# Kernel optimization log

Hardware: AMD Instinct MI355X
Metric: run time of the kernel (lower is better)

Reference implementation:

```python
import jax, jax.numpy as jnp
from jax import lax

D_MODEL = 1024
BATCH = 8
SEQ = 2048
DEPTH = 4
DEC_BATCH = 128
DEC_SEQ = 4

D_A = D_MODEL
H_A = 8
G_A = D_A // H_A
CHUNK_A = 128
D_B = D_MODEL
H_B = 8
DK = D_B // H_B
DV = D_B // H_B
CONV_W = 4
CHUNK_B = 64
ALPHA_DN = (2 * DEPTH) ** 0.25
BETA_DN = (8 * DEPTH) ** -0.25
LN_EPS = 1e-5
NORM_EPS = 1e-6
SPLITS = [D_A, 2 * D_A, 3 * D_A, 3 * D_A + 3 * D_B, 3 * D_A + 4 * D_B,
          3 * D_A + 4 * D_B + H_B, 3 * D_A + 4 * D_B + 2 * H_B,
          3 * D_A + 4 * D_B + 2 * H_B + D_MODEL]
P_IN = 3 * D_A + 4 * D_B + 2 * H_B + 2 * D_MODEL


def _layernorm(x, g=None, b=None):
    xf = x.astype(jnp.float32)
    mu = jnp.mean(xf, axis=-1, keepdims=True)
    var = jnp.mean(jnp.square(xf - mu), axis=-1, keepdims=True)
    y = (xf - mu) * lax.rsqrt(var + LN_EPS)
    if g is not None:
        y = y * g.astype(jnp.float32) + b.astype(jnp.float32)
    return y


def _rmsnorm(x, g):
    xf = x.astype(jnp.float32)
    return xf * lax.rsqrt(jnp.mean(jnp.square(xf), -1, keepdims=True) + NORM_EPS) * g.astype(jnp.float32)


def _l2norm(x):
    xf = x.astype(jnp.float32)
    return xf * lax.rsqrt(jnp.sum(jnp.square(xf), -1, keepdims=True) + NORM_EPS)


def _chunk_gmlp(u, v, z, w_s, b_s, lnv_g, lnv_b):
    B, L, _ = v.shape
    vn = _layernorm(v, lnv_g, lnv_b)
    if L <= CHUNK_A:
        lc, n_chunk = L, 1
    else:
        lc, n_chunk = CHUNK_A, -(-L // CHUNK_A)
    lp = lc * n_chunk
    vp = jnp.pad(vn, ((0, 0), (0, lp - L), (0, 0))).reshape(B, n_chunk, lc, H_A, G_A)
    ws = jnp.tril(w_s[:, :lc, :lc].astype(jnp.float32))
    s = jnp.einsum('hts,bnshc->bnthc', ws, vp) + b_s[:, :lc].astype(jnp.float32).T[None, None, :, :, None]
    s = s.reshape(B, lp, D_A)[:, :L]
    y = u.astype(jnp.float32) * s * jax.nn.silu(z.astype(jnp.float32))
    start = ((L - 1) // CHUNK_A) * CHUNK_A
    return y, vn[:, start:]


def _short_conv(x, buf, w):
    L = x.shape[1]
    xp = jnp.concatenate([buf.astype(x.dtype), x], axis=1)
    y = w[0] * xp[:, 0:L]
    for j in range(1, CONV_W):
        y = y + w[j] * xp[:, j:j + L]
    return jax.nn.silu(y), xp[:, -(CONV_W - 1):]


def _gated_delta(q, k, v, g, beta, s0):
    f32 = jnp.float32
    q, k, v, g, beta = (t.astype(f32) for t in (q, k, v, g, beta))
    B, H, L, dk = q.shape
    dv = v.shape[-1]
    C = min(CHUNK_B, L)
    pad = (-L) % C
    if pad:
        p4 = ((0, 0), (0, 0), (0, pad), (0, 0))
        p3 = ((0, 0), (0, 0), (0, pad))
        q, k, v = jnp.pad(q, p4), jnp.pad(k, p4), jnp.pad(v, p4)
        g, beta = jnp.pad(g, p3), jnp.pad(beta, p3)
    N = (L + pad) // C
    q = q * (dk ** -0.5)
    q = q.reshape(B, H, N, C, dk)
    k = k.reshape(B, H, N, C, dk)
    v = v.reshape(B, H, N, C, dv)
    beta = beta.reshape(B, H, N, C)
    gc = jnp.cumsum(g.reshape(B, H, N, C), axis=-1)
    kb = k * beta[..., None]
    vb = v * beta[..., None]
    tril_incl = jnp.tril(jnp.ones((C, C), dtype=bool))
    strict = jnp.tril(jnp.ones((C, C), dtype=bool), -1)
    decay = jnp.exp(jnp.where(tril_incl, gc[..., :, None] - gc[..., None, :], -jnp.inf))
    a_mat = jnp.where(strict, jnp.einsum('bhnid,bhnjd->bhnij', kb, k) * decay, 0.0)
    lhs = a_mat + jnp.eye(C, dtype=f32)
    u = lax.linalg.triangular_solve(lhs, vb, left_side=True, lower=True, unit_diagonal=True)
    w = lax.linalg.triangular_solve(lhs, kb * jnp.exp(gc)[..., None], left_side=True, lower=True, unit_diagonal=True)
    qk = jnp.where(tril_incl, jnp.einsum('bhnid,bhnjd->bhnij', q, k) * decay, 0.0)

    def step(S, xs):
        q_n, k_n, u_n, w_n, qk_n, gc_n = xs
        v_new = u_n - jnp.einsum('bhck,bhkv->bhcv', w_n, S)
        o = (jnp.einsum('bhck,bhkv->bhcv', q_n * jnp.exp(gc_n)[..., None], S)
             + jnp.einsum('bhcs,bhsv->bhcv', qk_n, v_new))
        g_last = gc_n[..., -1:]
        S = (S * jnp.exp(g_last)[..., None]
             + jnp.einsum('bhck,bhcv->bhkv', k_n * jnp.exp(g_last - gc_n)[..., None], v_new))
        return S, o

    xs = tuple(jnp.moveaxis(t, 2, 0) for t in (q, k, u, w, qk, gc))
    s_fin, o = lax.scan(step, s0.astype(f32), xs)
    o = jnp.moveaxis(o, 0, 2).reshape(B, H, N * C, dv)[:, :, :L]
    return o, s_fin


def _layer(x, c, conv_buf, s0, w_ada, b_ada, w_in, w_s, b_s, lnv_g, lnv_b, conv_w,
           a_log, dt_bias, onorm_g, w_pa, w_pb, w_o, ln_g, ln_b):
    B, L, _ = x.shape
    mod = jax.nn.silu(c) @ w_ada + b_ada
    shift, scale, gate = jnp.split(mod, 3, axis=-1)
    h = _layernorm(x) * (1.0 + scale[:, None].astype(jnp.float32)) + shift[:, None].astype(jnp.float32)
    h = h.astype(x.dtype)
    p = h @ w_in
    u_a, v_a, z_a, qkv, z_b, b_raw, a_raw, ga, gb = jnp.split(p, SPLITS, axis=-1)
    y_a, v_rows = _chunk_gmlp(jax.nn.gelu(u_a), jax.nn.gelu(v_a), z_a, w_s, b_s, lnv_g, lnv_b)
    qkv_c, conv_new = _short_conv(qkv, conv_buf, conv_w)
    q, k, v = jnp.split(qkv_c, 3, axis=-1)
    q = _l2norm(q.reshape(B, L, H_B, DK))
    k = _l2norm(k.reshape(B, L, H_B, DK))
    v = v.reshape(B, L, H_B, DV)
    g = -jnp.exp(a_log.astype(jnp.float32)) * jax.nn.softplus(a_raw.astype(jnp.float32) + dt_bias.astype(jnp.float32))
    beta = jax.nn.sigmoid(b_raw.astype(jnp.float32))
    o, s_new = _gated_delta(q.transpose(0, 2, 1, 3), k.transpose(0, 2, 1, 3), v.transpose(0, 2, 1, 3),
                            g.transpose(0, 2, 1), beta.transpose(0, 2, 1), s0)
    o = _rmsnorm(o.transpose(0, 2, 1, 3), onorm_g).reshape(B, L, D_B)
    y_b = o * jax.nn.silu(z_b.astype(jnp.float32))
    m = (jax.nn.sigmoid(ga.astype(jnp.float32)) * (y_a.astype(x.dtype) @ w_pa)
         + jax.nn.sigmoid(gb.astype(jnp.float32)) * (y_b.astype(x.dtype) @ w_pb))
    out = m.astype(x.dtype) @ w_o
    x_new = _layernorm(ALPHA_DN * x.astype(jnp.float32) + gate[:, None].astype(jnp.float32) * out.astype(jnp.float32),
                       ln_g, ln_b).astype(x.dtype)
    return x_new, conv_new, s_new, v_rows


def setup_inputs(seed: int = 0) -> dict:
    key = jax.random.key(seed)
    ks = jax.random.split(key, 24)
    f32 = jnp.float32

    def nrm(k, shape, s):
        return jax.random.normal(k, shape, f32) * s

    return {
        "x_prompt": nrm(ks[0], (BATCH, SEQ, D_MODEL), 1.0),
        "x_sample": nrm(ks[1], (DEC_BATCH, DEC_SEQ, D_MODEL), 1.0),
        "state_conv": nrm(ks[2], (DEPTH, DEC_BATCH, CONV_W - 1, 3 * D_B), 1.0),
        "state_ssm": nrm(ks[3], (DEPTH, DEC_BATCH, H_B, DK, DV), DK ** -0.5),
        "c_prompt": nrm(ks[4], (BATCH, D_MODEL), 1.0),
        "c_sample": nrm(ks[5], (DEC_BATCH, D_MODEL), 1.0),
        "w_ada": nrm(ks[6], (DEPTH, D_MODEL, 3 * D_MODEL), 0.5 * D_MODEL ** -0.5),
        "b_ada": nrm(ks[7], (DEPTH, 3 * D_MODEL), 0.02),
        "w_in": nrm(ks[8], (DEPTH, D_MODEL, P_IN), D_MODEL ** -0.5),
        "w_s": nrm(ks[9], (DEPTH, H_A, CHUNK_A, CHUNK_A), CHUNK_A ** -0.5),
        "b_s": nrm(ks[10], (DEPTH, H_A, CHUNK_A), 0.02),
        "lnv_g": 1.0 + nrm(ks[11], (DEPTH, D_A), 0.02),
        "lnv_b": nrm(ks[12], (DEPTH, D_A), 0.02),
        "conv_w": nrm(ks[13], (DEPTH, CONV_W, 3 * D_B), CONV_W ** -0.5),
        "a_log": jnp.log(jax.random.uniform(ks[14], (DEPTH, H_B), f32, 1.0, 16.0)),
        "dt_bias": nrm(ks[15], (DEPTH, H_B), 0.1),
        "onorm_g": 1.0 + nrm(ks[16], (DEPTH, DV), 0.02),
        "w_pa": nrm(ks[17], (DEPTH, D_A, D_MODEL), BETA_DN * D_A ** -0.5),
        "w_pb": nrm(ks[18], (DEPTH, D_B, D_MODEL), BETA_DN * D_B ** -0.5),
        "w_o": nrm(ks[19], (DEPTH, D_MODEL, D_MODEL), BETA_DN * D_MODEL ** -0.5),
        "ln_g": 1.0 + nrm(ks[20], (DEPTH, D_MODEL), 0.02),
        "ln_b": nrm(ks[21], (DEPTH, D_MODEL), 0.02),
    }


def reference(x_prompt, x_sample, state_conv, state_ssm, c_prompt, c_sample, w_ada, b_ada, w_in,
              w_s, b_s, lnv_g, lnv_b, conv_w, a_log, dt_bias, onorm_g, w_pa, w_pb, w_o, ln_g, ln_b):
    xp, xs = x_prompt, x_sample
    bp = x_prompt.shape[0]
    conv_p, ssm_p, vrow_p, conv_s, ssm_s, vrow_s = [], [], [], [], [], []
    for l in range(DEPTH):
        wl = (w_ada[l], b_ada[l], w_in[l], w_s[l], b_s[l], lnv_g[l], lnv_b[l], conv_w[l],
              a_log[l], dt_bias[l], onorm_g[l], w_pa[l], w_pb[l], w_o[l], ln_g[l], ln_b[l])
        buf0 = jnp.zeros((bp, CONV_W - 1, 3 * D_B), x_prompt.dtype)
        s_zero = jnp.zeros((bp, H_B, DK, DV), jnp.float32)
        xp, cp, sp, vp = _layer(xp, c_prompt, buf0, s_zero, *wl)
        xs, cs, ss, vs = _layer(xs, c_sample, state_conv[l], state_ssm[l], *wl)
        conv_p.append(cp.astype(state_conv.dtype))
        ssm_p.append(sp.astype(state_ssm.dtype))
        vrow_p.append(vp.astype(x_prompt.dtype))
        conv_s.append(cs.astype(state_conv.dtype))
        ssm_s.append(ss.astype(state_ssm.dtype))
        vrow_s.append(vs.astype(x_sample.dtype))
    return (xp, xs, jnp.stack(conv_p), jnp.stack(ssm_p), jnp.stack(vrow_p),
            jnp.stack(conv_s), jnp.stack(ssm_s), jnp.stack(vrow_s))
```

## Files before the change

### kernel.hip

```cpp
#include <hip/hip_runtime.h>
#include <hip/hip_cooperative_groups.h>
#include <cstdio>
namespace cg = cooperative_groups;

typedef unsigned short bf16_t;
typedef short bf16x8 __attribute__((ext_vector_type(8)));
typedef float f32x4 __attribute__((ext_vector_type(4)));
typedef unsigned u32x4 __attribute__((ext_vector_type(4)));

constexpr int D = 1024;
constexpr int NB = 8, SEQ = 2048, DEPTH = 4, DBT = 128, DSQ = 4;
constexpr int TP = NB * SEQ;
constexpr int TS = DBT * DSQ;
constexpr int T = TP + TS;
constexpr int PIN = 9232;
constexpr int PC = 9216;
constexpr int NPAD = 9344;
constexpr int NROWB = NB + DBT;
constexpr float ALPHA_DN = 1.681792830507429f;
constexpr float LN_EPS = 1e-5f, NORM_EPS = 1e-6f;
constexpr int C_UA = 0, C_VA = 1024, C_ZA = 2048, C_Q = 3072, C_ZB = 6144, C_GA = 7168, C_GB = 8192;

constexpr size_t O_Y_P = 0, O_Y_S = 16777216, O_CONV_P = 17301504, O_SSM_P = 17596416, O_CV_P = 21790720,
                 O_CONV_S = 25985024, O_SSM_S = 30703616, O_CV_S = 97812480;
// ... 53 lines not shown
    const float y2 = x * (1.5957691216057308f + 0.0713548162726f * x * x);
    return x * __builtin_amdgcn_rcpf(1.f + __builtin_amdgcn_exp2f(-1.4426950408889634f * y2));
}
__device__ __forceinline__ float softplus_f(float x) { return fmaxf(x, 0.f) + log1pf(__expf(-fabsf(x))); }
__device__ __forceinline__ float wave_sum(float v) {
#pragma unroll
    for (int o = 32; o >= 1; o >>= 1) v += __shfl_xor(v, o);
    return v;
}
__device__ __forceinline__ f32x4 mfma16(bf16x8 a, bf16x8 b, f32x4 c) { return __builtin_amdgcn_mfma_f32_16x16x32_bf16(a, b, c, 0, 0, 0); }
template <class Tp> __device__ __forceinline__ Tp ldg_b(const void* base, unsigned boff) { return *(const Tp*)((const char*)base + boff); }
template <class Tp> __device__ __forceinline__ void stg_b(void* base, unsigned boff, Tp v) { *(Tp*)((char*)base + boff) = v; }
__host__ __device__ constexpr int perm32(int k) { return (k & ~31) | (((k >> 2) & 3) << 3) | (((k >> 4) & 1) << 2) | (k & 3); }
__device__ __forceinline__ int opaque_tid() { int t = threadIdx.x; asm volatile("" : "+v"(t)); return t; }
__device__ __forceinline__ int opaque_zero() { int z = 0; asm volatile("" : "+v"(z)); return z; }
__device__ __forceinline__ int cond_row(int row) { return row < TP ? (row >> 11) : (NB + ((row - TP) >> 2)); }

template <int WGM = 8>
__device__ __forceinline__ void tile_map(int L, int ntiles, int nM, int nN, int& tm, int& tn) {
    const int q = ntiles / 8, r = ntiles % 8, xcd = L % 8, off = L / 8;
    const int g = (xcd < r ? xcd * (q + 1) : r * (q + 1) + (xcd - r) * q) + off;
    const int nig = WGM * nN, gid = g / nig, fm = gid * WGM, gsz = (nM - fm) < WGM ? (nM - fm) : WGM;
    tm = fm + (g % nig) % gsz;
    tn = (g % nig) / gsz;
}

template <int MT>
__device__ __forceinline__ void gemm_core(const bf16_t* __restrict__ A, const bf16_t* __restrict__ B, const int K,
                                          f32x4 (&acc)[MT][4], char* smem, const int tid) {
    const int lane = tid & 63, wid = tid >> 6, wr = wid >> 1, wc = wid & 1;
    const int srow = tid >> 3, sseg = (tid & 7) ^ ((tid >> 3) & 7);
    const bf16_t* ag = A + (size_t)srow * K + sseg * 8;
    const bf16_t* bg = B + (size_t)srow * K + sseg * 8;
    const int nk = K >> 6;
#define STAGE(BUF, KT) do { char* d_ = smem + (BUF) * 2 * TILE_BYTES + tid * 16; \
        _Pragma("unroll") for (int i = 0; i < MT; ++i) __builtin_amdgcn_global_load_lds((const unsigned*)(ag + (size_t)(32 * i) * K + (KT) * 64), (__attribute__((address_space(3))) unsigned*)(d_ + i * 4096), 16, 0, 0); \
        _Pragma("unroll") for (int i = 0; i < 4; ++i) __builtin_amdgcn_global_load_lds((const unsigned*)(bg + (size_t)(32 * i) * K + (KT) * 64), (__attribute__((address_space(3))) unsigned*)(d_ + TILE_BYTES + i * 4096), 16, 0, 0); } while (0)
#define COMPUTE(BUF) do { const char* cur = smem + (BUF) * 2 * TILE_BYTES; _Pragma("unroll") for (int kk = 0; kk < 2; ++kk) { \
        bf16x8 af[MT], bfr[4]; const int ko = kk ? kx1 : kx0; \
        _Pragma("unroll") for (int m = 0; m < MT; ++m) af[m] = *(const bf16x8*)(cur + aoff + m * 16 * 128 + ko); \
        _Pragma("unroll") for (int n = 0; n < 4; ++n) bfr[n] = *(const bf16x8*)(cur + boff + n * 16 * 128 + ko); \
        _Pragma("unroll") for (int m = 0; m < MT; ++m) _Pragma("unroll") for (int n = 0; n < 4; ++n) acc[m][n] = mfma16(bfr[n], af[m], acc[m][n]); } } while (0)
    const int fr = lane & 15, fq = lane >> 4;
    const int aoff = (wr * 16 * MT + fr) * 128;
    const int boff = TILE_BYTES + (wc * 64 + fr) * 128;
    const int kx0 = (fq ^ (fr & 7)) << 4, kx1 = ((4 + fq) ^ (fr & 7)) << 4;
    __syncthreads();
    STAGE(0, 0);
    asm volatile("s_waitcnt vmcnt(0)" ::: "memory");
    __syncthreads();
    for (int kt = 0; kt < nk; ++kt) {
        if (kt + 1 < nk) STAGE((kt + 1) & 1, kt + 1);
        COMPUTE(kt & 1);
        asm volatile("s_waitcnt vmcnt(0)" ::: "memory");
        __syncthreads();
    }
#undef STAGE
#undef COMPUTE
}

__device__ __forceinline__ int win_src_col(int np) {
    if (np < 7168) return np;
    if (np < 9216) return np + 16;
    if (np < 9232) return np - 9216 + 7168;
    return -1;
}
__device__ __forceinline__ void transpose_item(const float* __restrict__ src, int ld, bool is_win, bf16_t* __restrict__ dst, int kt, int nt, char* smem) {
    smem += opaque_zero();
    float* tile = (float*)smem;
    const int tid = opaque_tid();
    __syncthreads();
    const int nn = tid & 63, kq = tid >> 6;
    const int np = nt * 64 + nn;
    const int oc = is_win ? win_src_col(np) : np;
#pragma unroll
    for (int i = 0; i < 16; ++i) {
        const int kk = kq + 4 * i;
        tile[kk * 65 + nn] = oc >= 0 ? src[(size_t)(kt * 64 + kk) * ld + oc] : 0.f;
    }
    __syncthreads();
    const int r = tid >> 2, seg = tid & 3;
    unsigned pk[8];
#pragma unroll
    for (int j = 0; j < 8; ++j) pk[j] = pack2(tile[(seg * 16 + 2 * j) * 65 + r], tile[(seg * 16 + 2 * j + 1) * 65 + r]);
    uint4* d = (uint4*)(dst + (size_t)(nt * 64 + r) * 1024 + kt * 64 + seg * 16);
    d[0] = make_uint4(pk[0], pk[1], pk[2], pk[3]);
    d[1] = make_uint4(pk[4], pk[5], pk[6], pk[7]);
}

__device__ __forceinline__ void mod_item(const Params& p, int it, char* smem) {
    smem += opaque_zero();
    float* sc = (float*)smem;
    const int tid = opaque_tid();
    const int rg = it & 7, cb = (it >> 3) % 12, l = it / 96;
    __syncthreads();
    for (int idx = tid; idx < 17 * 1024; idx += 256) {
        const int r = idx >> 10, k = idx & 1023, row = rg * 17 + r;
        const float c = row < NB ? p.c_prompt[row * 1024 + k] : p.c_sample[(row - NB) * 1024 + k];
        sc[idx] = silu_f(c);
    }
    __syncthreads();
    const int col = cb * 256 + tid;
    float acc[17];
#pragma unroll
    for (int r = 0; r < 17; ++r) acc[r] = 0.f;
    const float* wp = p.w_ada + (size_t)l * 1024 * 3072 + col;
    for (int k = 0; k < 1024; k += 4) {
        const float w0 = wp[(size_t)(k + 0) * 3072], w1 = wp[(size_t)(k + 1) * 3072], w2 = wp[(size_t)(k + 2) * 3072], w3 = wp[(size_t)(k + 3) * 3072];
#pragma unroll
        for (int r = 0; r < 17; ++r) {
            const float4 s = *(const float4*)&sc[r * 1024 + k];
            acc[r] += s.x * w0 + s.y * w1 + s.z * w2 + s.w * w3;
        }
    }
    float* mod = (float*)(p.ws + OFF_MOD);
    const float bb = p.b_ada[l * 3072 + col];
#pragma unroll
    for (int r = 0; r < 17; ++r) mod[((size_t)l * NROWB + rg * 17 + r) * 3072 + col] = acc[r] + bb;
}

constexpr int N_TR_IN = (NPAD / 64) * 16;
constexpr int N_TR_SQ = 16 * 16;
constexpr int N_TR_LAYER = N_TR_IN + 3 * N_TR_SQ;
constexpr int N_P0_TR = DEPTH * N_TR_LAYER;
constexpr int N_P0_MOD = DEPTH * 12 * 8;

__device__ __forceinline__ void phase0(const Params& p, char* smem) {
    for (int it = blockIdx.x; it < N_P0_TR + N_P0_MOD; it += gridDim.x) {
        if (it < N_P0_TR) {
            const int l = it / N_TR_LAYER;
            int r = it % N_TR_LAYER;
            if (r < N_TR_IN) {
                transpose_item(p.w_in + (size_t)l * 1024 * PIN, PIN, true, (bf16_t*)(p.ws + OFF_WT_IN) + (size_t)l * NPAD * 1024, r & 15, r >> 4, smem);
            } else {
                r -= N_TR_IN;
                const int which = r / N_TR_SQ;
                r %= N_TR_SQ;
                const float* src = (which == 0 ? p.w_pa : which == 1 ? p.w_pb : p.w_o) + (size_t)l * 1024 * 1024;
                bf16_t* dst = (bf16_t*)(p.ws + (which == 0 ? OFF_WT_PA : which == 1 ? OFF_WT_PB : OFF_WT_O)) + (size_t)l * 1024 * 1024;
                transpose_item(src, 1024, false, dst, r & 15, r >> 4, smem);
            }
        } else {
            mod_item(p, it - N_P0_TR, smem);
        }
    }
}

__device__ __forceinline__ void phase_rows(const Params& p, int l) {
    const int tid = opaque_tid();
    const int lane = tid & 63;
    const int gw = blockIdx.x * 4 + (tid >> 6), nw = gridDim.x * 4;
    float* X = (float*)(p.ws + OFF_X);
    const float* TT = (const float*)(p.ws + OFF_TT);
    bf16_t* H = (bf16_t*)(p.ws + OFF_H);
    const float* mod = (const float*)(p.ws + OFF_MOD);
    for (int row = gw; row < T; row += nw) {
        float v[16];
        if (l == 0) {
            const float* src = row < TP ? p.x_prompt + (size_t)row * 1024 : p.x_sample + (size_t)(row - TP) * 1024;
#pragma unroll
            for (int j = 0; j < 4; ++j) {
                const float4 t = *(const float4*)(src + j * 256 + lane * 4);
                v[j * 4 + 0] = t.x; v[j * 4 + 1] = t.y; v[j * 4 + 2] = t.z; v[j * 4 + 3] = t.w;
            }
        } else {
            const float* src = TT + (size_t)row * 1024;
            float s = 0.f;
#pragma unroll
            for (int j = 0; j < 4; ++j) {
                const float4 t = *(const float4*)(src + j * 256 + lane * 4);
                v[j * 4 + 0] = t.x; v[j * 4 + 1] = t.y; v[j * 4 + 2] = t.z; v[j * 4 + 3] = t.w;
                s += t.x + t.y + t.z + t.w;
            }
            const float mean = wave_sum(s) * (1.f / 1024.f);
            float q = 0.f;
#pragma unroll
            for (int e = 0; e < 16; ++e) { v[e] -= mean; q += v[e] * v[e]; }
            const float rstd = rsqrtf(wave_sum(q) * (1.f / 1024.f) + LN_EPS);
            const float* g = p.ln_g + (l - 1) * 1024;
            const float* bb = p.ln_b + (l - 1) * 1024;
#pragma unroll
            for (int j = 0; j < 4; ++j) {
                const float4 gg = *(const float4*)(g + j * 256 + lane * 4);
                const float4 be = *(const float4*)(bb + j * 256 + lane * 4);
                v[j * 4 + 0] = v[j * 4 + 0] * rstd * gg.x + be.x;
                v[j * 4 + 1] = v[j * 4 + 1] * rstd * gg.y + be.y;
                v[j * 4 + 2] = v[j * 4 + 2] * rstd * gg.z + be.z;
                v[j * 4 + 3] = v[j * 4 + 3] * rstd * gg.w + be.w;
            }
        }
        if (l == DEPTH) {
            float* dst = row < TP ? p.out + O_Y_P + (size_t)row * 1024 : p.out + O_Y_S + (size_t)(row - TP) * 1024;
#pragma unroll
            for (int j = 0; j < 4; ++j) *(float4*)(dst + j * 256 + lane * 4) = make_float4(v[j * 4], v[j * 4 + 1], v[j * 4 + 2], v[j * 4 + 3]);
            continue;
        }
        if (lane == 0) *(float2*)((float*)(p.ws + OFF_STATS) + (size_t)row * 2) = make_float2(0.f, 0.f);
        {
            float* dst = X + (size_t)row * 1024;
            float s = 0.f;
#pragma unroll
            for (int j = 0; j < 4; ++j) {
                *(float4*)(dst + j * 256 + lane * 4) = make_float4(v[j * 4], v[j * 4 + 1], v[j * 4 + 2], v[j * 4 + 3]);
                s += v[j * 4] + v[j * 4 + 1] + v[j * 4 + 2] + v[j * 4 + 3];
            }
            const float mean = wave_sum(s) * (1.f / 1024.f);
            float q = 0.f;
#pragma unroll
            for (int e = 0; e < 16; ++e) { v[e] -= mean; q += v[e] * v[e]; }
            const float rstd = rsqrtf(wave_sum(q) * (1.f / 1024.f) + LN_EPS);
            const float* mrow = mod + ((size_t)l * NROWB + cond_row(row)) * 3072;
#pragma unroll
            for (int j = 0; j < 4; ++j) {
                const float4 sh = *(const float4*)(mrow + j * 256 + lane * 4);
                const float4 scl = *(const float4*)(mrow + 1024 + j * 256 + lane * 4);
                const float h0 = v[j * 4 + 0] * rstd * (1.f + scl.x) + sh.x;
                const float h1 = v[j * 4 + 1] * rstd * (1.f + scl.y) + sh.y;
                const float h2 = v[j * 4 + 2] * rstd * (1.f + scl.z) + sh.z;
                const float h3 = v[j * 4 + 3] * rstd * (1.f + scl.w) + sh.w;
                *(uint2*)(H + (size_t)row * 1024 + j * 256 + lane * 4) = make_uint2(pack2(h0, h1), pack2(h2, h3));
            }
        }
    }
}

__device__ __forceinline__ void phase_inproj(const Params& p, int l, char* smem) {
    const bf16_t* H = (const bf16_t*)(p.ws + OFF_H);
    const bf16_t* Wt = (const bf16_t*)(p.ws + OFF_WT_IN) + (size_t)l * NPAD * 1024;
    bf16_t* P = (bf16_t*)(p.ws + OFF_P);
    float* BETA = (float*)(p.ws + OFF_BETA);
    float* GLOG = (float*)(p.ws + OFF_GLOG);
    constexpr int nM = T / 128, nN = NPAD / 128, ntiles = nM * nN;
    for (int L = blockIdx.x; L < ntiles; L += gridDim.x) {
        const int tid = opaque_tid();
        const int lane = tid & 63, wid = tid >> 6, wr = wid >> 1, wc = wid & 1, fr = lane & 15, fq = lane >> 4;
        int tm, tn;
        tile_map(L, ntiles, nM, nN, tm, tn);
        f32x4 acc[4][4];
#pragma unroll
        for (int m = 0; m < 4; ++m)
#pragma unroll
            for (int n = 0; n < 4; ++n) acc[m][n] = (f32x4){0.f, 0.f, 0.f, 0.f};
        gemm_core<4>(H + (size_t)tm * 128 * 1024, Wt + (size_t)tn * 128 * 1024, 1024, acc, smem, tid);
        if (tn == 72) {
            if (wc == 0) {
#pragma unroll
                for (int m = 0; m < 4; ++m) {
                    const int row = tm * 128 + wr * 64 + m * 16 + fr;
#pragma unroll
                    for (int r = 0; r < 4; ++r) {
                        const float a = acc[m][0][r];
                        if (fq < 2) {
                            BETA[(size_t)row * 8 + fq * 4 + r] = sigmoid_f(a);
                        } else {
                            const int h = (fq - 2) * 4 + r;
                            GLOG[(size_t)row * 8 + h] = -__expf(p.a_log[l * 8 + h]) * softplus_f(a + p.dt_bias[l * 8 + h]);
                        }
                    }
                }
            }
        } else {
            const int kind = tn < 16 ? 0 : tn < 24 ? 1 : tn < 48 ? 2 : tn < 56 ? 1 : 3;
            char* st = smem + opaque_zero();
#pragma unroll
            for (int m = 0; m < 4; ++m) {
                const int rl = wr * 64 + m * 16 + fr;
#pragma unroll
                for (int n = 0; n < 4; ++n) {
                    const int cl = wc * 64 + n * 16 + fq * 4;
                    float a[4];
#pragma unroll
                    for (int r = 0; r < 4; ++r) {
                        const float x = acc[m][n][r];
                        a[r] = kind == 0 ? gelu_f(x) : kind == 1 ? silu_f(x) : kind == 2 ? x : sigmoid_f(x);
                    }
                    *(uint2*)(st + rl * 272 + cl * 2) = make_uint2(pack2(a[0], a[1]), pack2(a[2], a[3]));
                }
            }
            __syncthreads();
#pragma unroll
            for (int i = 0; i < 8; ++i) {
                const int rl = (tid >> 4) + 16 * i, sg = tid & 15;
                const u32x4 v = *(const u32x4*)(st + rl * 272 + sg * 16);
                *(u32x4*)(P + (size_t)(tm * 128 + rl) * PC + tn * 128 + sg * 8) = v;
                if (tn >= 8 && tn < 16) {
                    const float a0 = lo_bf(v[0]), a1 = hi_bf(v[0]), a2 = lo_bf(v[1]), a3 = hi_bf(v[1]), a4 = lo_bf(v[2]), a5 = hi_bf(v[2]), a6 = lo_bf(v[3]), a7 = hi_bf(v[3]);
                    float sm = ((a0 + a1) + (a2 + a3)) + ((a4 + a5) + (a6 + a7));
                    float sq = ((a0 * a0 + a1 * a1) + (a2 * a2 + a3 * a3)) + ((a4 * a4 + a5 * a5) + (a6 * a6 + a7 * a7));
#pragma unroll
                    for (int o = 1; o < 16; o <<= 1) { sm += __shfl_xor(sm, o); sq += __shfl_xor(sq, o); }
                    if (sg == 0) {
                        float* stp = (float*)(p.ws + OFF_STATS) + (size_t)(tm * 128 + rl) * 2;
                        atomicAdd(stp, sm);
                        atomicAdd(stp + 1, sq);
                    }
                }
            }
        }
    }
}

constexpr int T2_A = 256 * 64, T2_B = 128 * 64, T2_STAGE = T2_A + T2_B;
__device__ __forceinline__ void gemm_core256(const bf16_t* __restrict__ A, const bf16_t* __restrict__ B, const int K,
                                             f32x4 (&acc)[8][4], char* smem, const int tid) {
    const int lane = tid & 63, wid = tid >> 6, wr = wid >> 1, wc = wid & 1, fr = lane & 15, fq = lane >> 4;
    const int srow = tid >> 2, sseg = (tid & 3) ^ ((tid >> 3) & 3);
    const bf16_t* ag = A + (size_t)srow * K + sseg * 8;
    const bf16_t* bg = B + (size_t)srow * K + sseg * 8;
    const int sw = (fq ^ ((fr >> 1) & 3)) << 4;
    const int aoff = (wr * 128 + fr) * 64 + sw;
    const int boff = T2_A + (wc * 64 + fr) * 64 + sw;
    const int nk = K >> 5;
#define STAGE2(BUF, KT) do { char* d_ = smem + (BUF) * T2_STAGE + tid * 16; \
        _Pragma("unroll") for (int i = 0; i < 4; ++i) __builtin_amdgcn_global_load_lds((const unsigned*)(ag + (size_t)(64 * i) * K + (KT) * 32), (__attribute__((address_space(3))) unsigned*)(d_ + i * 4096), 16, 0, 0); \
        _Pragma("unroll") for (int i = 0; i < 2; ++i) __builtin_amdgcn_global_load_lds((const unsigned*)(bg + (size_t)(64 * i) * K + (KT) * 32), (__attribute__((address_space(3))) unsigned*)(d_ + T2_A + i * 4096), 16, 0, 0); } while (0)
    __syncthreads();
    STAGE2(0, 0);
    STAGE2(1, 1);
    asm volatile("s_waitcnt vmcnt(6)" ::: "memory");
    __builtin_amdgcn_s_barrier();
    asm volatile("" ::: "memory");
    int cb = 0, nb = 2;
    for (int kt = 0; kt < nk; ++kt) {
        const char* cur = smem + cb * T2_STAGE;
        bf16x8 bfr[4], af[8];
#pragma unroll
        for (int n = 0; n < 4; ++n) bfr[n] = *(const bf16x8*)(cur + boff + n * 16 * 64);
#pragma unroll
        for (int m = 0; m < 8; ++m) af[m] = *(const bf16x8*)(cur + aoff + m * 16 * 64);
        __builtin_amdgcn_sched_barrier(0);
#pragma unroll
        for (int m = 0; m < 8; ++m)
#pragma unroll
            for (int n = 0; n < 4; ++n) acc[m][n] = mfma16(bfr[n], af[m], acc[m][n]);
        __builtin_amdgcn_sched_barrier(0);
        if (kt + 2 < nk) STAGE2(nb, kt + 2);
        if (kt + 2 < nk) asm volatile("s_waitcnt vmcnt(6)" ::: "memory");
        else asm volatile("s_waitcnt vmcnt(0)" ::: "memory");
        __builtin_amdgcn_s_barrier();
        asm volatile("" ::: "memory");
        cb = cb == 2 ? 0 : cb + 1;
        nb = nb == 2 ? 0 : nb + 1;
    }
#undef STAGE2
    __syncthreads();
}

__device__ __forceinline__ void phase_inproj256(const Params& p, int l, char* smem) {
    const bf16_t* H = (const bf16_t*)(p.ws + OFF_H);
    const bf16_t* Wt = (const bf16_t*)(p.ws + OFF_WT_IN) + (size_t)l * NPAD * 1024;
    bf16_t* P = (bf16_t*)(p.ws + OFF_P);
    float* BETA = (float*)(p.ws + OFF_BETA);
    float* GLOG = (float*)(p.ws + OFF_GLOG);
    constexpr int nM = T / 256, nN = NPAD / 128, ntiles = nM * nN;
    for (int L = blockIdx.x; L < ntiles; L += gridDim.x) {
        const int tid = opaque_tid();
        const int lane = tid & 63, wid = tid >> 6, wr = wid >> 1, wc = wid & 1, fr = lane & 15, fq = lane >> 4;
        int tm, tn;
        tile_map<4>(L, ntiles, nM, nN, tm, tn);
        f32x4 acc[8][4];
#pragma unroll
        for (int m = 0; m < 8; ++m)
#pragma unroll
            for (int n = 0; n < 4; ++n) acc[m][n] = (f32x4){0.f, 0.f, 0.f, 0.f};
        gemm_core256(H + (size_t)tm * 256 * 1024, Wt + (size_t)tn * 128 * 1024, 1024, acc, smem, tid);
        if (tn == 72) {
            if (wc == 0) {
#pragma unroll
                for (int m = 0; m < 8; ++m) {
                    const int row = tm * 256 + wr * 128 + m * 16 + fr;
#pragma unroll
                    for (int r = 0; r < 4; ++r) {
                        const float a = acc[m][0][r];
                        if (fq < 2) {
                            BETA[(size_t)row * 8 + fq * 4 + r] = sigmoid_f(a);
                        } else {
                            const int h = (fq - 2) * 4 + r;
                            GLOG[(size_t)row * 8 + h] = -__expf(p.a_log[l * 8 + h]) * softplus_f(a + p.dt_bias[l * 8 + h]);
                        }
                    }
                }
            }
        } else {
            const int kind = tn < 16 ? 0 : tn < 24 ? 1 : tn < 48 ? 2 : tn < 56 ? 1 : 3;
            char* st = smem + opaque_zero();
#pragma unroll
            for (int m = 0; m < 8; ++m) {
                const int rl = wr * 128 + m * 16 + fr;
#pragma unroll
                for (int n = 0; n < 4; ++n) {
                    const int cl = wc * 64 + n * 16 + fq * 4;
                    float a[4];
#pragma unroll
                    for (int r = 0; r < 4; ++r) {
                        const float x = acc[m][n][r];
                        a[r] = kind == 0 ? gelu_f(x) : kind == 1 ? silu_f(x) : kind == 2 ? x : sigmoid_f(x);
                    }
                    *(uint2*)(st + rl * 272 + cl * 2) = make_uint2(pack2(a[0], a[1]), pack2(a[2], a[3]));
                }
            }
            __syncthreads();
#pragma unroll 4
            for (int i = 0; i < 16; ++i) {
                const int rl = (tid >> 4) + 16 * i, sg = tid & 15;
                const u32x4 v = *(const u32x4*)(st + rl * 272 + sg * 16);
                *(u32x4*)(P + (size_t)(tm * 256 + rl) * PC + tn * 128 + sg * 8) = v;
                if (tn >= 8 && tn < 16) {
                    const float a0 = lo_bf(v[0]), a1 = hi_bf(v[0]), a2 = lo_bf(v[1]), a3 = hi_bf(v[1]), a4 = lo_bf(v[2]), a5 = hi_bf(v[2]), a6 = lo_bf(v[3]), a7 = hi_bf(v[3]);
                    float sm = ((a0 + a1) + (a2 + a3)) + ((a4 + a5) + (a6 + a7));
                    float sq = ((a0 * a0 + a1 * a1) + (a2 * a2 + a3 * a3)) + ((a4 * a4 + a5 * a5) + (a6 * a6 + a7 * a7));
#pragma unroll
                    for (int o = 1; o < 16; o <<= 1) { sm += __shfl_xor(sm, o); sq += __shfl_xor(sq, o); }
                    if (sg == 0) {
                        float* stp = (float*)(p.ws + OFF_STATS) + (size_t)(tm * 256 + rl) * 2;
                        atomicAdd(stp, sm);
                        atomicAdd(stp + 1, sq);
                    }
                }
            }
        }
    }
}

__device__ __forceinline__ void phase_merge(const Params& p, int l, char* smem) {
    const bf16_t* YA = (const bf16_t*)(p.ws + OFF_YA);
    const bf16_t* YB = (const bf16_t*)(p.ws + OFF_YB);
    const bf16_t* Wa = (const bf16_t*)(p.ws + OFF_WT_PA) + (size_t)l * 1024 * 1024;
    const bf16_t* Wb = (const bf16_t*)(p.ws + OFF_WT_PB) + (size_t)l * 1024 * 1024;
    const bf16_t* P = (const bf16_t*)(p.ws + OFF_P);
    bf16_t* MM = (bf16_t*)(p.ws + OFF_MM);
    constexpr int RT = 96, MT = 3;
    constexpr int nM = T / RT, nN = 8, ntiles = nM * nN;
    for (int L = blockIdx.x; L < ntiles; L += gridDim.x) {
        const int tid = opaque_tid();
        const int lane = tid & 63, wid = tid >> 6, wr = wid >> 1, wc = wid & 1, fr = lane & 15, fq = lane >> 4;
        int tm, tn;
        tile_map(L, ntiles, nM, nN, tm, tn);
        f32x4 acc[MT][4];
#pragma unroll
        for (int m = 0; m < MT; ++m)
#pragma unroll
            for (int n = 0; n < 4; ++n) acc[m][n] = (f32x4){0.f, 0.f, 0.f, 0.f};
        gemm_core<MT>(YA + (size_t)tm * RT * 1024, Wa + (size_t)tn * 128 * 1024, 1024, acc, smem, tid);
        uint2* park = (uint2*)(p.ws + OFF_PARK) + (size_t)blockIdx.x * 4096 + tid;
#pragma unroll
        for (int m = 0; m < MT; ++m) {
            const int row = tm * RT + wr * 16 * MT + m * 16 + fr;
#pragma unroll
            for (int n = 0; n < 4; ++n) {
                const int col = tn * 128 + wc * 64 + n * 16 + fq * 4;
                const uint2 g = *(const uint2*)(P + (size_t)row * PC + C_GA + col);
                park[(m * 4 + n) * 256] = make_uint2(pack2(acc[m][n][0] * lo_bf(g.x), acc[m][n][1] * hi_bf(g.x)),
                                                     pack2(acc[m][n][2] * lo_bf(g.y), acc[m][n][3] * hi_bf(g.y)));
                acc[m][n] = (f32x4){0.f, 0.f, 0.f, 0.f};
            }
            __builtin_amdgcn_sched_barrier(0);
        }
        gemm_core<MT>(YB + (size_t)tm * RT * 1024, Wb + (size_t)tn * 128 * 1024, 1024, acc, smem, tid);
        char* st = smem + opaque_zero();
#pragma unroll
        for (int m = 0; m < MT; ++m) {
            const int rl = wr * 16 * MT + m * 16 + fr;
            const int row = tm * RT + rl;
#pragma unroll
            for (int n = 0; n < 4; ++n) {
                const int cl = wc * 64 + n * 16 + fq * 4;
                const uint2 g = *(const uint2*)(P + (size_t)row * PC + C_GB + tn * 128 + cl);
                const uint2 pm = park[(m * 4 + n) * 256];
                const float a0 = lo_bf(pm.x) + acc[m][n][0] * lo_bf(g.x);
                const float a1 = hi_bf(pm.x) + acc[m][n][1] * hi_bf(g.x);
                const float a2 = lo_bf(pm.y) + acc[m][n][2] * lo_bf(g.y);
                const float a3 = hi_bf(pm.y) + acc[m][n][3] * hi_bf(g.y);
                *(uint2*)(st + rl * 272 + cl * 2) = make_uint2(pack2(a0, a1), pack2(a2, a3));
            }
            __builtin_amdgcn_sched_barrier(0);
        }
        __syncthreads();
#pragma unroll
        for (int i = 0; i < RT / 16; ++i) {
            const int rl = (tid >> 4) + 16 * i, sg = tid & 15;
            const u32x4 v = *(const u32x4*)(st + rl * 272 + sg * 16);
            *(u32x4*)(MM + (size_t)(tm * RT + rl) * 1024 + tn * 128 + sg * 8) = v;
        }
    }
}

__device__ __forceinline__ void phase_outproj(const Params& p, int l, char* smem) {
    const bf16_t* MM = (const bf16_t*)(p.ws + OFF_MM);
    const bf16_t* Wo = (const bf16_t*)(p.ws + OFF_WT_O) + (size_t)l * 1024 * 1024;
    const float* X = (const float*)(p.ws + OFF_X);
    float* TT = (float*)(p.ws + OFF_TT);
    const float* mod = (const float*)(p.ws + OFF_MOD);
    constexpr int RT = 96, MT = 3;
    constexpr int nM = T / RT, nN = 8, ntiles = nM * nN;
    for (int L = blockIdx.x; L < ntiles; L += gridDim.x) {
        const int tid = opaque_tid();
        const int lane = tid & 63, wid = tid >> 6, wr = wid >> 1, wc = wid & 1, fr = lane & 15, fq = lane >> 4;
        int tm, tn;
        tile_map(L, ntiles, nM, nN, tm, tn);
        f32x4 acc[MT][4];
#pragma unroll
        for (int m = 0; m < MT; ++m)
#pragma unroll
            for (int n = 0; n < 4; ++n) acc[m][n] = (f32x4){0.f, 0.f, 0.f, 0.f};
        gemm_core<MT>(MM + (size_t)tm * RT * 1024, Wo + (size_t)tn * 128 * 1024, 1024, acc, smem, tid);
        float* st = (float*)(smem + opaque_zero());
#pragma unroll
        for (int m = 0; m < MT; ++m)
#pragma unroll
            for (int n = 0; n < 4; ++n) *(f32x4*)(st + (wr * 16 * MT + m * 16 + fr) * 132 + wc * 64 + n * 16 + fq * 4) = acc[m][n];
        __syncthreads();
#pragma unroll 4
        for (int i = 0; i < RT / 8; ++i) {
            const int rl = (tid >> 5) + 8 * i, c4 = (tid & 31) * 4;
            const int row = tm * RT + rl, col = tn * 128 + c4;
            const f32x4 a = *(const f32x4*)(st + rl * 132 + c4);
            const float4 x = *(const float4*)(X + (size_t)row * 1024 + col);
            const float4 g = *(const float4*)(mod + ((size_t)l * NROWB + cond_row(row)) * 3072 + 2048 + col);
            *(float4*)(TT + (size_t)row * 1024 + col) = make_float4(ALPHA_DN * x.x + g.x * a[0], ALPHA_DN * x.y + g.y * a[1],
                                                                    ALPHA_DN * x.z + g.z * a[2], ALPHA_DN * x.w + g.w * a[3]);
        }
    }
}

__device__ __forceinline__ void gmlp_prompt_item(const Params& p, int l, int it, char* smem) {
    smem += opaque_zero();
    const int tid = opaque_tid(), lane = tid & 63, wid = tid >> 6, wr = wid >> 1, wc = wid & 1, fr = lane & 15, fq = lane >> 4;
    const int h = it & 7, n = (it >> 3) & 15, b = it >> 7;
    const int tok0 = b * SEQ + n * 128;
    const bf16_t* P = (const bf16_t*)(p.ws + OFF_P);
    bf16_t* YA = (bf16_t*)(p.ws + OFF_YA);
    bf16_t* Wt = (bf16_t*)smem;
    bf16_t* VnT = Wt + 128 * 136;
    float* mu = (float*)(smem + 2 * 34816);
    float* rs = mu + 128;
    __syncthreads();
    {
        const int t = tid >> 1, half = tid & 1;
        if (half == 0) {
            const float2 sv = *(const float2*)((const float*)(p.ws + OFF_STATS) + (size_t)(tok0 + t) * 2);
            const float mean = sv.x * (1.f / 1024.f);
            const float var = fmaxf(sv.y * (1.f / 1024.f) - mean * mean, 0.f);
            mu[t] = mean;
            rs[t] = rsqrtf(var + LN_EPS);
        }
        const float* wsrc = p.w_s + ((size_t)(l * 8 + h) * 128 + t) * 128 + half * 64;
#pragma unroll
        for (int i = 0; i < 8; ++i) {
            const float4 w0 = *(const float4*)(wsrc + i * 8);
            const float4 w1 = *(const float4*)(wsrc + i * 8 + 4);
            const int s0 = half * 64 + i * 8;
            const float e0 = s0 + 0 <= t ? w0.x : 0.f, e1 = s0 + 1 <= t ? w0.y : 0.f, e2 = s0 + 2 <= t ? w0.z : 0.f, e3 = s0 + 3 <= t ? w0.w : 0.f;
            const float e4 = s0 + 4 <= t ? w1.x : 0.f, e5 = s0 + 5 <= t ? w1.y : 0.f, e6 = s0 + 6 <= t ? w1.z : 0.f, e7 = s0 + 7 <= t ? w1.w : 0.f;
            *(uint4*)(Wt + t * 136 + s0) = make_uint4(pack2(e0, e1), pack2(e2, e3), pack2(e4, e5), pack2(e6, e7));
        }
    }
    __syncthreads();
    {
        const int c = tid & 127, sg = tid >> 7;
        const float gam = p.lnv_g[l * 1024 + h * 128 + c], bet = p.lnv_b[l * 1024 + h * 128 + c];
        const bf16_t* src = P + (size_t)tok0 * PC + C_VA + h * 128 + c;
        float* cv = p.out + O_CV_P + ((size_t)(l * NB + b) * 128) * 1024 + h * 128 + c;
#pragma unroll
        for (int oct = 0; oct < 8; ++oct) {
            const int s0 = sg * 64 + oct * 8;
            float e[8];
#pragma unroll
            for (int j = 0; j < 8; ++j) {
                const float x = bf2f(src[(size_t)(s0 + j) * PC]);
                e[j] = (x - mu[s0 + j]) * rs[s0 + j] * gam + bet;
            }
            if (n == 15) {
#pragma unroll
                for (int j = 0; j < 8; ++j) cv[(size_t)(s0 + j) * 1024] = e[j];
            }
            *(uint4*)(VnT + c * 136 + s0) = make_uint4(pack2(e[0], e[1]), pack2(e[2], e[3]), pack2(e[4], e[5]), pack2(e[6], e[7]));
        }
    }
    __syncthreads();
    f32x4 acc[4][4];
#pragma unroll
    for (int m = 0; m < 4; ++m)
#pragma unroll
        for (int nn = 0; nn < 4; ++nn) acc[m][nn] = (f32x4){0.f, 0.f, 0.f, 0.f};
#pragma unroll
    for (int ks = 0; ks < 4; ++ks) {
        bf16x8 af[4], bfr[4];
#pragma unroll
        for (int m = 0; m < 4; ++m) af[m] = *(const bf16x8*)(Wt + (wr * 64 + m * 16 + fr) * 136 + ks * 32 + fq * 8);
#pragma unroll
        for (int nn = 0; nn < 4; ++nn) bfr[nn] = *(const bf16x8*)(VnT + (wc * 64 + nn * 16 + fr) * 136 + ks * 32 + fq * 8);
#pragma unroll
        for (int m = 0; m < 4; ++m)
#pragma unroll
            for (int nn = 0; nn < 4; ++nn) acc[m][nn] = mfma16(bfr[nn], af[m], acc[m][nn]);
    }
#pragma unroll
    for (int m = 0; m < 4; ++m) {
        const int t = wr * 64 + m * 16 + fr;
        const float bs = p.b_s[(l * 8 + h) * 128 + t];
        const bf16_t* prow = P + (size_t)(tok0 + t) * PC + h * 128;
#pragma unroll
        for (int nn = 0; nn < 4; ++nn) {
            const int c = wc * 64 + nn * 16 + fq * 4;
            const uint2 u = *(const uint2*)(prow + C_UA + c);
            const uint2 z = *(const uint2*)(prow + C_ZA + c);
            const float y0 = lo_bf(u.x) * (acc[m][nn][0] + bs) * lo_bf(z.x);
            const float y1 = hi_bf(u.x) * (acc[m][nn][1] + bs) * hi_bf(z.x);
            const float y2 = lo_bf(u.y) * (acc[m][nn][2] + bs) * lo_bf(z.y);
            const float y3 = hi_bf(u.y) * (acc[m][nn][3] + bs) * hi_bf(z.y);
            *(uint2*)(YA + (size_t)(tok0 + t) * 1024 + h * 128 + c) = make_uint2(pack2(y0, y1), pack2(y2, y3));
        }
    }
}

__device__ __forceinline__ void gmlp_sample_item(const Params& p, int l, int b, char* smem) {
    smem += opaque_zero();
    const int tid = opaque_tid(), lane = tid & 63, wid = tid >> 6;
    const int tok0 = TP + b * DSQ;
    const bf16_t* P = (const bf16_t*)(p.ws + OFF_P);
    bf16_t* YA = (bf16_t*)(p.ws + OFF_YA);
    float* red = (float*)smem;
    __syncthreads();
    const int c4 = tid * 4;
    float x[4][4];
    float s[4], ss[4];
#pragma unroll
    for (int t = 0; t < 4; ++t) {
        const uint2 u = *(const uint2*)(P + (size_t)(tok0 + t) * PC + C_VA + c4);
        x[t][0] = lo_bf(u.x); x[t][1] = hi_bf(u.x); x[t][2] = lo_bf(u.y); x[t][3] = hi_bf(u.y);
        s[t] = wave_sum(x[t][0] + x[t][1] + x[t][2] + x[t][3]);
        ss[t] = wave_sum(x[t][0] * x[t][0] + x[t][1] * x[t][1] + x[t][2] * x[t][2] + x[t][3] * x[t][3]);
    }
    if (lane == 0) {
#pragma unroll
        for (int t = 0; t < 4; ++t) { red[wid * 8 + t] = s[t]; red[wid * 8 + 4 + t] = ss[t]; }
    }
    __syncthreads();
    const float4 gam = *(const float4*)(p.lnv_g + l * 1024 + c4);
    const float4 bet = *(const float4*)(p.lnv_b + l * 1024 + c4);
    float vn[4][4];
#pragma unroll
    for (int t = 0; t < 4; ++t) {
        const float st = red[t] + red[8 + t] + red[16 + t] + red[24 + t];
        const float sst = red[4 + t] + red[12 + t] + red[20 + t] + red[28 + t];
        const float mean = st * (1.f / 1024.f);
        const float rstd = rsqrtf(fmaxf(sst * (1.f / 1024.f) - mean * mean, 0.f) + LN_EPS);
        vn[t][0] = (x[t][0] - mean) * rstd * gam.x + bet.x;
        vn[t][1] = (x[t][1] - mean) * rstd * gam.y + bet.y;
        vn[t][2] = (x[t][2] - mean) * rstd * gam.z + bet.z;
        vn[t][3] = (x[t][3] - mean) * rstd * gam.w + bet.w;
        *(float4*)(p.out + O_CV_S + ((size_t)(l * DBT + b) * DSQ + t) * 1024 + c4) = make_float4(vn[t][0], vn[t][1], vn[t][2], vn[t][3]);
    }
    const int h = c4 >> 7;
#pragma unroll
    for (int t = 0; t < 4; ++t) {
        const float bs = p.b_s[(l * 8 + h) * 128 + t];
        float a[4] = {bs, bs, bs, bs};
#pragma unroll
        for (int sidx = 0; sidx <= t; ++sidx) {
            const float w = p.w_s[((size_t)(l * 8 + h) * 128 + t) * 128 + sidx];
#pragma unroll
            for (int e = 0; e < 4; ++e) a[e] += w * vn[sidx][e];
        }
        const uint2 u = *(const uint2*)(P + (size_t)(tok0 + t) * PC + C_UA + c4);
        const uint2 z = *(const uint2*)(P + (size_t)(tok0 + t) * PC + C_ZA + c4);
        const float y0 = lo_bf(u.x) * a[0] * lo_bf(z.x), y1 = hi_bf(u.x) * a[1] * hi_bf(z.x);
        const float y2 = lo_bf(u.y) * a[2] * lo_bf(z.y), y3 = hi_bf(u.y) * a[3] * hi_bf(z.y);
        *(uint2*)(YA + (size_t)(tok0 + t) * 1024 + c4) = make_uint2(pack2(y0, y1), pack2(y2, y3));
    }
}

__device__ __forceinline__ void conv_state_item(const Params& p, int l, int it) {
    const bf16_t* P = (const bf16_t*)(p.ws + OFF_P);
    const bool pr = it < NB;
    const int b = pr ? it : it - NB;
    const int tokb = pr ? b * SEQ + SEQ - 3 : TP + b * DSQ + 1;
    float* dst = pr ? p.out + O_CONV_P + (size_t)(l * NB + b) * 3 * 3072 : p.out + O_CONV_S + (size_t)(l * DBT + b) * 3 * 3072;
    for (int idx = opaque_tid(); idx < 3 * 768; idx += 256) {
        const int j = idx / 768, c = (idx % 768) * 4;
        const uint2 u = *(const uint2*)(P + (size_t)(tokb + j) * PC + C_Q + c);
        *(float4*)(dst + j * 3072 + c) = make_float4(lo_bf(u.x), hi_bf(u.x), lo_bf(u.y), hi_bf(u.y));
    }
}

__device__ __forceinline__ void gdn_sample_item(const Params& p, int l, int it, char* smem) {
    smem += opaque_zero();
    const int tid = opaque_tid(), lane = tid & 63, wid = tid >> 6;
    const int b = it >> 3, h = it & 7;
    const int tok0 = TP + b * DSQ;
    const bf16_t* P = (const bf16_t*)(p.ws + OFF_P);
    const float* BETA = (const float*)(p.ws + OFF_BETA);
    const float* GLOG = (const float*)(p.ws + OFF_GLOG);
    bf16_t* YB = (bf16_t*)(p.ws + OFF_YB);
    float* qs = (float*)smem;
    float* ks = qs + 512;
    float* vs = ks + 512;
    float* red = vs + 512;
    float* part = red + 16;
    float* opart = part + 1024;
    float* red2 = opart + 1024;
    __syncthreads();
    const int j = tid & 127;
    const bool isk = tid >= 128;
    float y1[4], y2[4];
    {
        const int cq = (isk ? 1024 : 0) + h * 128 + j;
        const float* sc = p.state_conv + (size_t)(l * DBT + b) * 3 * 3072;
        const float* cw = p.conv_w + (size_t)l * 4 * 3072;
        float xr[7];
#pragma unroll
        for (int r = 0; r < 3; ++r) xr[r] = sc[r * 3072 + cq];
#pragma unroll
        for (int t = 0; t < 4; ++t) xr[3 + t] = bf2f(P[(size_t)(tok0 + t) * PC + C_Q + cq]);
        const float w0 = cw[cq], w1 = cw[3072 + cq], w2 = cw[2 * 3072 + cq], w3 = cw[3 * 3072 + cq];
#pragma unroll
        for (int t = 0; t < 4; ++t) y1[t] = silu_f(w0 * xr[t] + w1 * xr[t + 1] + w2 * xr[t + 2] + w3 * xr[t + 3]);
        if (!isk) {
            const int cv = 2048 + h * 128 + j;
#pragma unroll
            for (int r = 0; r < 3; ++r) xr[r] = sc[r * 3072 + cv];
// ... 575 lines not shown
```

Baseline: 5.248 ms.

## Prefetch next tile's first K-stage during epilogue in 256-row input projection GEMM

The 256x128 GEMM core now issues the first K-stage load of the block's next tile into buffer 0 before returning, so that load overlaps the activation and store epilogue of the current tile. The epilogue stages its output through a separate LDS region past the GEMM buffers and writes it in two 128-row halves, so it no longer aliases the prefetched stage. The in-loop prefetch of stage kt+2 is moved ahead of the MFMA block and the surrounding sched_barriers and syncthreads are removed, which also gives more time to hide load latency. The risks are LDS-size and hazard correctness: the staging region at offset 36864 needs room for 128 rows of 272 bytes, and the buffer reuse ordering across the removed syncs has to stay correct.

```diff
diff --git a/kernel.hip b/kernel.hip
--- a/kernel.hip
+++ b/kernel.hip
@@ -379,7 +379,8 @@
 
 constexpr int T2_A = 256 * 64, T2_B = 128 * 64, T2_STAGE = T2_A + T2_B;
 __device__ __forceinline__ void gemm_core256(const bf16_t* __restrict__ A, const bf16_t* __restrict__ B, const int K,
-                                             f32x4 (&acc)[8][4], char* smem, const int tid) {
+                                             f32x4 (&acc)[8][4], char* smem, const int tid,
+                                             const bool pre, const bf16_t* __restrict__ An, const bf16_t* __restrict__ Bn) {
     const int lane = tid & 63, wid = tid >> 6, wr = wid >> 1, wc = wid & 1, fr = lane & 15, fq = lane >> 4;
     const int srow = tid >> 2, sseg = (tid & 3) ^ ((tid >> 3) & 3);
     const bf16_t* ag = A + (size_t)srow * K + sseg * 8;
@@ -391,14 +392,14 @@
 #define STAGE2(BUF, KT) do { char* d_ = smem + (BUF) * T2_STAGE + tid * 16; \
         _Pragma("unroll") for (int i = 0; i < 4; ++i) __builtin_amdgcn_global_load_lds((const unsigned*)(ag + (size_t)(64 * i) * K + (KT) * 32), (__attribute__((address_space(3))) unsigned*)(d_ + i * 4096), 16, 0, 0); \
         _Pragma("unroll") for (int i = 0; i < 2; ++i) __builtin_amdgcn_global_load_lds((const unsigned*)(bg + (size_t)(64 * i) * K + (KT) * 32), (__attribute__((address_space(3))) unsigned*)(d_ + T2_A + i * 4096), 16, 0, 0); } while (0)
-    __syncthreads();
-    STAGE2(0, 0);
+    if (!pre) STAGE2(0, 0);
     STAGE2(1, 1);
     asm volatile("s_waitcnt vmcnt(6)" ::: "memory");
     __builtin_amdgcn_s_barrier();
     asm volatile("" ::: "memory");
     int cb = 0, nb = 2;
     for (int kt = 0; kt < nk; ++kt) {
+        if (kt + 2 < nk) STAGE2(nb, kt + 2);
         const char* cur = smem + cb * T2_STAGE;
         bf16x8 bfr[4], af[8];
 #pragma unroll
@@ -410,8 +411,6 @@
         for (int m = 0; m < 8; ++m)
 #pragma unroll
             for (int n = 0; n < 4; ++n) acc[m][n] = mfma16(bfr[n], af[m], acc[m][n]);
-        __builtin_amdgcn_sched_barrier(0);
-        if (kt + 2 < nk) STAGE2(nb, kt + 2);
         if (kt + 2 < nk) asm volatile("s_waitcnt vmcnt(6)" ::: "memory");
         else asm volatile("s_waitcnt vmcnt(0)" ::: "memory");
         __builtin_amdgcn_s_barrier();
@@ -420,7 +419,15 @@
         nb = nb == 2 ? 0 : nb + 1;
     }
 #undef STAGE2
-    __syncthreads();
+    if (An != nullptr) {
+        const bf16_t* agn = An + (size_t)srow * K + sseg * 8;
+        const bf16_t* bgn = Bn + (size_t)srow * K + sseg * 8;
+        char* d_ = smem + tid * 16;
+#pragma unroll
+        for (int i = 0; i < 4; ++i) __builtin_amdgcn_global_load_lds((const unsigned*)(agn + (size_t)(64 * i) * K), (__attribute__((address_space(3))) unsigned*)(d_ + i * 4096), 16, 0, 0);
+#pragma unroll
+        for (int i = 0; i < 2; ++i) __builtin_amdgcn_global_load_lds((const unsigned*)(bgn + (size_t)(64 * i) * K), (__attribute__((address_space(3))) unsigned*)(d_ + T2_A + i * 4096), 16, 0, 0);
+    }
 }
 
 __device__ __forceinline__ void phase_inproj256(const Params& p, int l, char* smem) {
@@ -430,17 +437,23 @@
     float* BETA = (float*)(p.ws + OFF_BETA);
     float* GLOG = (float*)(p.ws + OFF_GLOG);
     constexpr int nM = T / 256, nN = NPAD / 128, ntiles = nM * nN;
+    bool pre = false;
     for (int L = blockIdx.x; L < ntiles; L += gridDim.x) {
         const int tid = opaque_tid();
         const int lane = tid & 63, wid = tid >> 6, wr = wid >> 1, wc = wid & 1, fr = lane & 15, fq = lane >> 4;
         int tm, tn;
         tile_map<4>(L, ntiles, nM, nN, tm, tn);
+        const bool has_next = L + (int)gridDim.x < ntiles;
+        int tmn = 0, tnn = 0;
+        if (has_next) tile_map<4>(L + (int)gridDim.x, ntiles, nM, nN, tmn, tnn);
         f32x4 acc[8][4];
 #pragma unroll
         for (int m = 0; m < 8; ++m)
 #pragma unroll
             for (int n = 0; n < 4; ++n) acc[m][n] = (f32x4){0.f, 0.f, 0.f, 0.f};
-        gemm_core256(H + (size_t)tm * 256 * 1024, Wt + (size_t)tn * 128 * 1024, 1024, acc, smem, tid);
+        gemm_core256(H + (size_t)tm * 256 * 1024, Wt + (size_t)tn * 128 * 1024, 1024, acc, smem, tid, pre,
+                     has_next ? H + (size_t)tmn * 256 * 1024 : nullptr, Wt + (size_t)tnn * 128 * 1024);
+        pre = has_next;
         if (tn == 72) {
             if (wc == 0) {
 #pragma unroll
@@ -460,40 +473,55 @@
             }
         } else {
             const int kind = tn < 16 ? 0 : tn < 24 ? 1 : tn < 48 ? 2 : tn < 56 ? 1 : 3;
-            char* st = smem + opaque_zero();
-#pragma unroll
-            for (int m = 0; m < 8; ++m) {
-                const int rl = wr * 128 + m * 16 + fr;
+            char* st = smem + 36864 + opaque_zero();
+            unsigned pk[8][4][2];
+#pragma unroll
+            for (int m = 0; m < 8; ++m)
 #pragma unroll
                 for (int n = 0; n < 4; ++n) {
-                    const int cl = wc * 64 + n * 16 + fq * 4;
                     float a[4];
 #pragma unroll
                     for (int r = 0; r < 4; ++r) {
                         const float x = acc[m][n][r];
                         a[r] = kind == 0 ? gelu_f(x) : kind == 1 ? silu_f(x) : kind == 2 ? x : sigmoid_f(x);
                     }
-                    *(uint2*)(st + rl * 272 + cl * 2) = make_uint2(pack2(a[0], a[1]), pack2(a[2], a[3]));
+                    pk[m][n][0] = pack2(a[0], a[1]);
+                    pk[m][n][1] = pack2(a[2], a[3]);
                 }
-            }
-            __syncthreads();
+#pragma unroll
+            for (int hh = 0; hh < 2; ++hh) {
+                if (wr == hh) {
+#pragma unroll
+                    for (int m = 0; m < 8; ++m)
+#pragma unroll
+                        for (int n = 0; n < 4; ++n)
+                            *(uint2*)(st + (m * 16 + fr) * 272 + (wc * 64 + n * 16 + fq * 4) * 2) = make_uint2(pk[m][n][0], pk[m][n][1]);
+                }
+                asm volatile("s_waitcnt lgkmcnt(0)" ::: "memory");
+                __builtin_amdgcn_s_barrier();
+                asm volatile("" ::: "memory");
 #pragma unroll 4
-            for (int i = 0; i < 16; ++i) {
-                const int rl = (tid >> 4) + 16 * i, sg = tid & 15;
-                const u32x4 v = *(const u32x4*)(st + rl * 272 + sg * 16);
-                *(u32x4*)(P + (size_t)(tm * 256 + rl) * PC + tn * 128 + sg * 8) = v;
-                if (tn >= 8 && tn < 16) {
-                    const float a0 = lo_bf(v[0]), a1 = hi_bf(v[0]), a2 = lo_bf(v[1]), a3 = hi_bf(v[1]), a4 = lo_bf(v[2]), a5 = hi_bf(v[2]), a6 = lo_bf(v[3]), a7 = hi_bf(v[3]);
-                    float sm = ((a0 + a1) + (a2 + a3)) + ((a4 + a5) + (a6 + a7));
-                    float sq = ((a0 * a0 + a1 * a1) + (a2 * a2 + a3 * a3)) + ((a4 * a4 + a5 * a5) + (a6 * a6 + a7 * a7));
-#pragma unroll
-                    for (int o = 1; o < 16; o <<= 1) { sm += __shfl_xor(sm, o); sq += __shfl_xor(sq, o); }
-                    if (sg == 0) {
-                        float* stp = (float*)(p.ws + OFF_STATS) + (size_t)(tm * 256 + rl) * 2;
-                        atomicAdd(stp, sm);
-                        atomicAdd(stp + 1, sq);
+                for (int i = 0; i < 8; ++i) {
+                    const int rl = (tid >> 4) + 16 * i, sg = tid & 15;
+                    const int row = tm * 256 + hh * 128 + rl;
+                    const u32x4 v = *(const u32x4*)(st + rl * 272 + sg * 16);
+                    *(u32x4*)(P + (size_t)row * PC + tn * 128 + sg * 8) = v;
+                    if (tn >= 8 && tn < 16) {
+                        const float a0 = lo_bf(v[0]), a1 = hi_bf(v[0]), a2 = lo_bf(v[1]), a3 = hi_bf(v[1]), a4 = lo_bf(v[2]), a5 = hi_bf(v[2]), a6 = lo_bf(v[3]), a7 = hi_bf(v[3]);
+                        float sm = ((a0 + a1) + (a2 + a3)) + ((a4 + a5) + (a6 + a7));
+                        float sq = ((a0 * a0 + a1 * a1) + (a2 * a2 + a3 * a3)) + ((a4 * a4 + a5 * a5) + (a6 * a6 + a7 * a7));
+#pragma unroll
+                        for (int o = 1; o < 16; o <<= 1) { sm += __shfl_xor(sm, o); sq += __shfl_xor(sq, o); }
+                        if (sg == 0) {
+                            float* stp = (float*)(p.ws + OFF_STATS) + (size_t)row * 2;
+                            atomicAdd(stp, sm);
+                            atomicAdd(stp + 1, sq);
+                        }
                     }
                 }
+                asm volatile("s_waitcnt lgkmcnt(0)" ::: "memory");
+                __builtin_amdgcn_s_barrier();
+                asm volatile("" ::: "memory");
             }
         }
     }
```

New measurement: 5.247 ms. Within noise of the previous version (-0.0%).
